# Kernel tuning notes

Hardware: AMD Instinct MI355X
Metric: run time of the kernel (lower is better)

Reference implementation:

```python
"""Hybrid decoder trunk: DEPTH layers, each a single pre-RMSNorm mixer sub-layer with two
parallel causal token-mixer branches (gated short convolution, multi-scale retention).
The branches are merged with per-channel sigmoid gates (Griffin-style) and one output
projection, then added to the residual stream. A final RMSNorm closes the trunk.

Inputs:  x (BATCH, SEQ, D_MODEL) float32 plus per-layer weights (leading DEPTH axis).
Output:  (BATCH, SEQ, D_MODEL).
"""
import jax, jax.numpy as jnp
from jax import lax
import numpy as np

D_MODEL = 1024
BATCH = 4
SEQ = 4096
DEPTH = 2

CONV_WIDTH = 3
D_CONV = D_MODEL
RET_HEADS = 4
RET_QK_DIM = D_MODEL // RET_HEADS
RET_V_DIM = 2 * D_MODEL // RET_HEADS
D_RET_QK = RET_HEADS * RET_QK_DIM
D_RET_V = RET_HEADS * RET_V_DIM
CHUNK = 128
ROPE_BASE = 10000.0
EPS = 1e-6
SPLITS = (D_CONV, D_CONV, D_CONV, D_CONV, D_RET_QK, D_RET_QK, D_RET_V, D_RET_V, D_MODEL, D_MODEL)
D_IN = sum(SPLITS)


def rmsnorm(x, g):
    xf = x.astype(jnp.float32)
    y = xf * lax.rsqrt(jnp.mean(xf * xf, axis=-1, keepdims=True) + EPS)
    return (y * g.astype(jnp.float32)).astype(x.dtype)


def short_conv_branch(b_gate, c_gate, xv, z, conv_w, conv_b, w_out):
    """y = W_out( silu(z) * B * conv3( C * x ) ), causal depthwise conv over positions."""
    u = c_gate * xv
    u = lax.conv_general_dilated(
        u, conv_w[:, None, :],
        window_strides=(1,), padding=[(CONV_WIDTH - 1, 0)],
        dimension_numbers=('NWC', 'WIO', 'NWC'),
        feature_group_count=D_CONV) + conv_b
    y = b_gate * u * jax.nn.silu(z)
    return y @ w_out


def rotary(t, cos, sin):
    t1, t2 = jnp.split(t, 2, axis=-1)
    c = cos[None, :, None, :]
    s = sin[None, :, None, :]
    return jnp.concatenate([t1 * c - t2 * s, t1 * s + t2 * c], axis=-1)


def retention_branch(q, k, v, z, w_out):
    """Multi-scale retention, chunkwise-recurrent form, per-head decay gamma_h."""
    bsz, seq, _ = q.shape
    n_chunks = seq // CHUNK
    f32 = jnp.float32
    q = q.reshape(bsz, seq, RET_HEADS, RET_QK_DIM).astype(f32)
    k = k.reshape(bsz, seq, RET_HEADS, RET_QK_DIM).astype(f32)
    v = v.reshape(bsz, seq, RET_HEADS, RET_V_DIM).astype(f32)

    pos = jnp.arange(seq, dtype=f32)
    inv_freq = ROPE_BASE ** (-jnp.arange(0, RET_QK_DIM, 2, dtype=f32) / RET_QK_DIM)
    ang = pos[:, None] * inv_freq[None, :]
    cos, sin = jnp.cos(ang), jnp.sin(ang)
    q = rotary(q, cos, sin)
    k = rotary(k, cos, sin) * (RET_QK_DIM ** -0.5)

    log_gamma = jnp.log(1.0 - jnp.exp2(-5.0 - jnp.arange(RET_HEADS, dtype=f32)))
    idx = jnp.arange(CHUNK, dtype=f32)
    rel = idx[:, None] - idx[None, :]
    decay_in = jnp.where(rel[None] >= 0,
                         jnp.exp(jnp.maximum(rel, 0.0)[None] * log_gamma[:, None, None]),
                         0.0)
    xi = jnp.exp((idx + 1.0)[:, None] * log_gamma[None, :])
    zeta = jnp.exp((CHUNK - 1.0 - idx)[:, None] * log_gamma[None, :])
    chunk_decay = jnp.exp(CHUNK * log_gamma)

    qc = q.reshape(bsz, n_chunks, CHUNK, RET_HEADS, RET_QK_DIM)
    kc = k.reshape(bsz, n_chunks, CHUNK, RET_HEADS, RET_QK_DIM)
    vc = v.reshape(bsz, n_chunks, CHUNK, RET_HEADS, RET_V_DIM)

    s = jnp.einsum('bnihd,bnjhd->bnhij', qc, kc) * decay_in[None, None]
    o_in = jnp.einsum('bnhij,bnjhe->bnihe', s, vc)

    def step(state, inp):
        qn, kn, vn = inp
        cross = jnp.einsum('bihd,bhde->bihe', qn, state) * xi[None, :, :, None]
        state = state * chunk_decay[None, :, None, None] + jnp.einsum(
            'bjhd,bjhe->bhde', kn * zeta[None, :, :, None], vn)
        return state, cross

    s0 = jnp.zeros((bsz, RET_HEADS, RET_QK_DIM, RET_V_DIM), f32)
    _, o_cross = lax.scan(step, s0, (jnp.moveaxis(qc, 1, 0), jnp.moveaxis(kc, 1, 0),
                                     jnp.moveaxis(vc, 1, 0)))
    o = (o_in + jnp.moveaxis(o_cross, 0, 1)).reshape(bsz, seq, RET_HEADS, RET_V_DIM)

    o = o * lax.rsqrt(jnp.mean(o * o, axis=-1, keepdims=True) + EPS)
    o = o.reshape(bsz, seq, D_RET_V).astype(z.dtype) * jax.nn.silu(z)
    return o @ w_out


def setup_inputs(seed: int = 0) -> dict:
    key = jax.random.key(seed)
    ks = jax.random.split(key, 10)
    f32 = jnp.float32
    x = jax.random.normal(ks[0], (BATCH, SEQ, D_MODEL), f32)
    norm_g = 1.0 + 0.01 * jax.random.normal(ks[1], (DEPTH, D_MODEL), f32)
    w_in = jax.random.normal(ks[2], (DEPTH, D_MODEL, D_IN), f32) * D_MODEL ** -0.5
    conv_w = jax.random.normal(ks[3], (DEPTH, CONV_WIDTH, D_CONV), f32) * CONV_WIDTH ** -0.5
    conv_b = 0.01 * jax.random.normal(ks[4], (DEPTH, D_CONV), f32)
    w_a_out = jax.random.normal(ks[5], (DEPTH, D_CONV, D_MODEL), f32) * D_CONV ** -0.5
    w_b_out = jax.random.normal(ks[6], (DEPTH, D_RET_V, D_MODEL), f32) * D_RET_V ** -0.5
    w_o = jax.random.normal(ks[7], (DEPTH, D_MODEL, D_MODEL), f32) * D_MODEL ** -0.5
    final_g = 1.0 + 0.01 * jax.random.normal(ks[8], (D_MODEL,), f32)
    return {"x": x, "norm_g": norm_g, "w_in": w_in, "conv_w": conv_w, "conv_b": conv_b,
            "w_a_out": w_a_out, "w_b_out": w_b_out, "w_o": w_o, "final_g": final_g}


def reference(x, norm_g, w_in, conv_w, conv_b, w_a_out, w_b_out, w_o, final_g):
    split_points = list(np.cumsum(SPLITS)[:-1])
    for layer in range(DEPTH):
        h = rmsnorm(x, norm_g[layer])
        proj = h @ w_in[layer]
        b_a, c_a, x_a, z_a, q, k, v, z_b, g_a, g_b = jnp.split(proj, split_points, axis=-1)
        y_a = short_conv_branch(b_a, c_a, x_a, z_a, conv_w[layer], conv_b[layer], w_a_out[layer])
        y_b = retention_branch(q, k, v, z_b, w_b_out[layer])
        merged = jax.nn.sigmoid(g_a) * y_a + jax.nn.sigmoid(g_b) * y_b
        x = x + merged @ w_o[layer]
    return rmsnorm(x, final_g)
```

## Files before the change

kernel.hip:

```cpp
#include <hip/hip_runtime.h>
#include <cstdio>
#include <cstdint>
#ifndef N_LAUNCHES_DEFINED
#endif
namespace pg8 {
#define PG8_LAS __attribute__((address_space(3)))
typedef unsigned short bf16_t;
typedef short bf16x8 __attribute__((ext_vector_type(8)));
typedef float f32x4 __attribute__((ext_vector_type(4)));
typedef unsigned u32x4 __attribute__((ext_vector_type(4)));
constexpr int BM = 256, BK = 64, HALF = 128, HTB = HALF * BK * 2  , STAGE_BYTES = 8 * HTB, NXCD = 8, WGM = 8;

__host__ __device__ __forceinline__ int lds_byte(int r, int c) { const int st = (r >> 4) * 2 + (c >> 5), rr = r & 15, cc = c & 31, ob = rr * 64 + cc * 2; return st * 1024 + (ob ^ (((ob >> 9) & 1) << 5)); }
__host__ __device__ __forceinline__ void stage_rc(int b, int& R, int& C) { const int st = b / 1024, sb = b % 1024, swz = sb ^ (((sb >> 9) & 1) << 5); R = (st >> 1) * 16 + swz / 64; C = (st & 1) * 32 + (swz % 64) / 2; }
__host__ __device__ __forceinline__ int perm32(int rho) { const int n = rho >> 4, i = rho & 15; return 8 * (i >> 2) + 4 * n + (i & 3); }

struct Unit { int pm, pn; };
struct Gemm { const bf16_t* A; const bf16_t* Bt; int M, N, K; };

struct StaticOrder {
    int nM, nN, nwg, G, c;
    __host__ __device__ void init(int M, int N, int G_, int c_) { nM = M / BM; nN = N / BM; nwg = nM * nN; G = G_; c = c_; }
    __host__ __device__ bool next(int i, Unit& u) const {
        const long L = (long)i * G + c; if (L >= nwg) return false;
        int wgid = (int)L; { const int q = nwg / NXCD, r = nwg % NXCD, xcd = wgid % NXCD, off = wgid / NXCD; wgid = (xcd < r ? xcd * (q + 1) : r * (q + 1) + (xcd - r) * q) + off; }
        const int nig = WGM * nN, gid = wgid / nig, fm = gid * WGM, gsz = (nM - fm) < WGM ? (nM - fm) : WGM;
        u.pm = fm + ((wgid % nig) % gsz); u.pn = (wgid % nig) / gsz; return true;
    }
    __device__ __forceinline__ void a_ready(const Unit&) const {}
    __device__ __forceinline__ void done(const Unit&) const {}
};
__device__ __forceinline__ unsigned cvt_pk_bf16(float lo, float hi) { unsigned r; asm volatile("v_cvt_pk_bf16_f32 %0, %1, %2" : "=v"(r) : "v"(lo), "v"(hi)); return r; }
template <class Epi, class Sched, bool ALIGN_EPI = false, bool SP2 = false>
__device__ __forceinline__ void gemm_phase(PG8_LAS unsigned char* lds, const Gemm g, const Sched& S, const Epi& E) {
    int tid_ = threadIdx.x; asm volatile("" : "+v"(tid_));
    const int tid = tid_, wid = __builtin_amdgcn_readfirstlane(tid >> 6), lane = tid & 63, wr = wid >> 2, wc = wid & 3, fr = lane & 15, fq = lane >> 4;
    const int K = g.K, nt = K / BK;
    unsigned voffA[2], voffB[2];
#pragma unroll
    for (int i = 0; i < 2; ++i) { int R, C; stage_rc(tid * 16 + i * 8192, R, C); const int Rb = Epi::PERM ? ((R & ~31) + perm32(R & 31)) : R;
        voffA[i] = (unsigned)(R * K + C) * 2u; voffB[i] = (unsigned)(Rb * K + C) * 2u; }
    const size_t kstep = (size_t)(BK * 2);
    const size_t hstep = (size_t)HALF * K * 2;
    const size_t tstep = 2 * hstep;
    const unsigned ldsw = (unsigned)wid * 1024u;
    const int aoff = lds_byte(wr * 64 + fr, fq * 8), boff = lds_byte(wc * 32 + fr, fq * 8);
#define PG8_SA(b, h) (((b) * 2 + (h)) * HTB)
#define PG8_SB(b, h) ((4 + (b) * 2 + (h)) * HTB)
#define PG8_STAGE(bufoff, gbase, voff) do { _Pragma("unroll") for (int _i = 0; _i < 2; ++_i) \
        __builtin_amdgcn_global_load_lds((const unsigned*)((const char*)(gbase) + (voff)[_i]), (PG8_LAS unsigned*)(lds + (bufoff) + ldsw + _i * 8192), 16, 0, 0); } while (0)
#define PG8_LDA(dst, b, h) do { _Pragma("unroll") for (int m = 0; m < 4; ++m) _Pragma("unroll") for (int k = 0; k < 2; ++k) dst[m][k] = *(const PG8_LAS bf16x8*)(lds + PG8_SA(b, h) + aoff + m * 2048 + k * 1024); } while (0)
#define PG8_LDB(dst, b, h) do { _Pragma("unroll") for (int n = 0; n < 2; ++n) _Pragma("unroll") for (int k = 0; k < 2; ++k) dst[n][k] = *(const PG8_LAS bf16x8*)(lds + PG8_SB(b, h) + boff + n * 2048 + k * 1024); } while (0)
#define PG8_MMA(ai, bj, At, Bt) do { __builtin_amdgcn_s_setprio(1); _Pragma("unroll") for (int m = 0; m < 4; ++m) _Pragma("unroll") for (int n = 0; n < 2; ++n) _Pragma("unroll") for (int k = 0; k < 2; ++k) \
        acc[ai][bj][m][n] = __builtin_amdgcn_mfma_f32_16x16x32_bf16(Bt[n][k], At[m][k], acc[ai][bj][m][n], 0, 0, 0); __builtin_amdgcn_s_setprio(0); } while (0)
#define PG8_WAIT_V(n) asm volatile("s_waitcnt vmcnt(" #n ")" ::: "memory")
#define PG8_WAIT_L(n) asm volatile("s_waitcnt lgkmcnt(" #n ")" ::: "memory")
#define PG8_BAR __builtin_amdgcn_s_barrier()
// ... 68 lines not shown
#pragma unroll
        for (int a = 0; a < 2; ++a)
#pragma unroll
            for (int b = 0; b < 2; ++b)
#pragma unroll
                for (int m = 0; m < 4; ++m)
#pragma unroll
                    for (int n = 0; n < 2; ++n) acc[a][b][m][n] = (f32x4){0.f, 0.f, 0.f, 0.f};
        cur = nxt; cA = nA; cB = nB; ++ui;
        if constexpr (ALIGN_EPI) { if (wr == 1) PG8_BAR; }
    }
    PG8_WAIT_V(0);
    if constexpr (!ALIGN_EPI) { if (wr == 0) PG8_BAR; }
    PG8_BAR;
    if constexpr (Epi::AFTER_DRAIN) { E.fused(acc, cur, wr, wc, fr, fq, lds, wid, lane); S.done(cur); }
#undef PG8_SA
#undef PG8_SB
#undef PG8_STAGE
#undef PG8_LDA
#undef PG8_LDB
#undef PG8_MMA
#undef PG8_WAIT_V
#undef PG8_WAIT_L
#undef PG8_BAR
#undef PG8_SCHED
}
}

constexpr int BATCH = 4, T = 4096, D = 1024, M = BATCH * T, DIN = 12288, DEPTH = 2, NWAVES = 8;
constexpr int NA = 8192, NB = 4096;
constexpr float EPS = 1e-6f;
#ifndef N_LAUNCHES
#define N_LAUNCHES 1
#endif
constexpr int NPHASES = 1 + 7 * DEPTH;

constexpr size_t MiB = 1u << 20;
constexpr size_t WS_CTL = 0, CTL_ZERO_BYTES = 1 * MiB;
constexpr size_t WS_R1 = 1 * MiB, WS_R2 = 326 * MiB;
constexpr size_t RW_IN = 0, RW_A = 24 * MiB, RW_B = 26 * MiB, RW_O = 30 * MiB;
constexpr size_t WS_COS = 33 * MiB, WS_SIN = 35 * MiB;
constexpr size_t WS_RSTD = 37 * MiB, WS_SSQ = 37 * MiB + 65536;
constexpr size_t WS_XB = 38 * MiB;
constexpr size_t WS_U = 70 * MiB, WS_BZ = 102 * MiB;
constexpr size_t WS_QT = 134 * MiB, WS_KT = 166 * MiB;
constexpr size_t WS_V = 198 * MiB;
constexpr size_t WS_O = 262 * MiB;
constexpr size_t WS_SG = WS_QT;
constexpr size_t WS_YAG = WS_V;
constexpr size_t WS_MG = WS_U;
constexpr size_t WS_END = 358 * MiB;
constexpr int CW_BAR = 4096;

constexpr int RING_BYTES = 131072, LDSCTL_OFF = RING_BYTES, MISC_OFF = LDSCTL_OFF + 320, LDS_BYTES = 147456;

#define GAS __attribute__((address_space(1)))
#define LAS __attribute__((address_space(3)))
typedef unsigned short bf16;
typedef unsigned v4u __attribute__((ext_vector_type(4)));
typedef unsigned v2u __attribute__((ext_vector_type(2)));
typedef float f32x4 __attribute__((ext_vector_type(4)));
typedef float f32x16 __attribute__((ext_vector_type(16)));
typedef short bf16x8 __attribute__((ext_vector_type(8)));
typedef short s16x4 __attribute__((ext_vector_type(4)));
typedef float f32x2_t __attribute__((ext_vector_type(2)));
typedef __bf16 bf16x2_t __attribute__((ext_vector_type(2)));
typedef GAS unsigned gu32;
#define LDS_WAIT() asm volatile("s_waitcnt lgkmcnt(0)" ::: "memory")
#define MFMA32(a, b, c) __builtin_amdgcn_mfma_f32_32x32x16_bf16((a), (b), (c), 0, 0, 0)

__device__ __forceinline__ unsigned pk2(float lo, float hi) { f32x2_t v = {lo, hi}; bf16x2_t b = __builtin_convertvector(v, bf16x2_t); return __builtin_bit_cast(unsigned, b); }
__device__ __forceinline__ float bf_lo(unsigned u) { return __uint_as_float(u << 16); }
__device__ __forceinline__ float bf_hi(unsigned u) { return __uint_as_float(u & 0xffff0000u); }
__device__ __forceinline__ float sigm(float x) { return __builtin_amdgcn_rcpf(1.0f + __expf(-x)); }
__device__ __forceinline__ int crow(int r, int hi) { return (r & 3) + 8 * (r >> 2) + 4 * hi; }
__device__ __forceinline__ float log2_gamma(int h) { return h == 0 ? -0.04580368961312479f : h == 1 ? -0.02272007650008353f : h == 2 ? -0.011315313227834146f : -0.005646563141142063f; }
typedef short v4i16_t __attribute__((ext_vector_type(4)));
__device__ __forceinline__ s16x4 vtr(const LAS char* p) { return __builtin_bit_cast(s16x4, __builtin_amdgcn_ds_read_tr16_b64_v4i16((LAS v4i16_t*)p)); }
__device__ __forceinline__ bf16x8 trpair(const LAS char* p, int hi_off) { const s16x4 lo = vtr(p), hi = vtr(p + hi_off); return (bf16x8){lo[0], lo[1], lo[2], lo[3], hi[0], hi[1], hi[2], hi[3]}; }

using pg8::Unit;
struct EpiA {
    static constexpr bool PERM = false, AFTER_DRAIN = false;
    const float* rstd; const float* cosT; const float* sinT; bf16* U; bf16* BZ; bf16* QT; bf16* KT; bf16* V;
    __device__ __forceinline__ void operator()(const f32x4 (&acc)[2][2][4][2], const Unit& u, int wr, int wc, int fr, int fq) const {
        const int row0 = u.pm * 256 + wr * 64 + fr;
        if (u.pn < 16) {
            const int ch0 = u.pn * 64 + wc * 16 + fq * 4;
#pragma unroll
            for (int ai = 0; ai < 2; ++ai)
#pragma unroll
                for (int m = 0; m < 4; ++m) {
                    const int row = row0 + ai * 128 + m * 16; const float rs = rstd[row];
                    const f32x4 b = acc[ai][0][m][0] * rs, c = acc[ai][0][m][1] * rs, x = acc[ai][1][m][0] * rs, z = acc[ai][1][m][1] * rs;
                    const f32x4 uu = c * x; f32x4 bz;
#pragma unroll
                    for (int j = 0; j < 4; ++j) bz[j] = b[j] * z[j] * sigm(z[j]);
                    v2u w0, w1; w0.x = pk2(uu[0], uu[1]); w0.y = pk2(uu[2], uu[3]); w1.x = pk2(bz[0], bz[1]); w1.y = pk2(bz[2], bz[3]);
                    *(v2u*)(U + (size_t)row * 1024 + ch0) = w0; *(v2u*)(BZ + (size_t)row * 1024 + ch0) = w1;
                    asm volatile("" ::: "memory");
                }
        } else if (u.pn < 24) {
            const int hd = (u.pn - 16) & 3; const bool isk = u.pn >= 20; bf16* dst = isk ? KT : QT;
            const float lg = log2_gamma(hd); const int f0 = wc * 32 + fq * 8;
#pragma unroll
            for (int ai = 0; ai < 2; ++ai)
#pragma unroll
// ... 254 lines not shown
#pragma unroll
        for (int j = 0; j < 4; ++j) xr[64 * j] = v[j] * r * gr[64 * j];
    }
}
__device__ __forceinline__ void rotary_tables(Frame& F, float* cosT, float* sinT) {
    const int gt = F.vcu * (NWAVES * 64) + F.tid, NT = F.G * NWAVES * 64;
    for (int idx = gt; idx < T * 128; idx += NT) {
        const int pos = idx >> 7, f = idx & 127;
        double inv = 1.0, bq = 0.930572040929699;
#pragma unroll
        for (int bit = 0; bit < 7; ++bit) { if ((f >> bit) & 1) inv *= bq; bq *= bq; }
        const double a = (double)pos * inv;
        const double kd = __builtin_rint(a * 0.6366197723675814);
        const double r = (a - kd * 1.5707963267948966) - kd * 6.123233995736766e-17;
        const double r2 = r * r;
        double sp = -1.0 / 355687428096000.0;
        sp = sp * r2 + 1.0 / 1307674368000.0; sp = sp * r2 - 1.0 / 6227020800.0; sp = sp * r2 + 1.0 / 39916800.0; sp = sp * r2 - 1.0 / 362880.0;
        sp = sp * r2 + 1.0 / 5040.0; sp = sp * r2 - 1.0 / 120.0; sp = sp * r2 + 1.0 / 6.0; const double sn = r - r * r2 * sp;
        double cp = 1.0 / 20922789888000.0;
        cp = cp * r2 - 1.0 / 87178291200.0; cp = cp * r2 + 1.0 / 479001600.0; cp = cp * r2 - 1.0 / 3628800.0; cp = cp * r2 + 1.0 / 40320.0;
        cp = cp * r2 - 1.0 / 720.0; cp = cp * r2 + 1.0 / 24.0; cp = cp * r2 - 0.5; const double cs = 1.0 + r2 * cp;
        const int k = (int)kd & 3;
        const double c = (k == 0) ? cs : (k == 1) ? -sn : (k == 2) ? -cs : sn;
        const double s = (k == 0) ? sn : (k == 1) ? cs : (k == 2) ? -sn : -cs;
        cosT[idx] = (float)c; sinT[idx] = (float)s;
    }
}
__device__ __forceinline__ void conv_pass(Frame& F, const bf16* U, bf16* BZ, const float* cw, const float* cb) {
    const int gt = F.vcu * (NWAVES * 64) + F.tid, NT = F.G * NWAVES * 64;
    for (int v = gt; v < M * 128; v += NT) {
        const int row = v >> 7, c8 = (v & 127) * 8, t = row & (T - 1);
        const v4u z4 = {0u, 0u, 0u, 0u};
        const v4u u0 = *(const v4u*)(U + (size_t)row * 1024 + c8);
        const v4u u1 = t >= 1 ? *(const v4u*)(U + (size_t)(row - 1) * 1024 + c8) : z4;
        const v4u u2 = t >= 2 ? *(const v4u*)(U + (size_t)(row - 2) * 1024 + c8) : z4;
        bf16* bp = BZ + (size_t)row * 1024 + c8; const v4u bz = *(const v4u*)bp;
        float w0[8], w1[8], w2[8], bb[8];
        *(f32x4*)&w0[0] = *(const f32x4*)(cw + c8); *(f32x4*)&w0[4] = *(const f32x4*)(cw + c8 + 4);
        *(f32x4*)&w1[0] = *(const f32x4*)(cw + 1024 + c8); *(f32x4*)&w1[4] = *(const f32x4*)(cw + 1024 + c8 + 4);
        *(f32x4*)&w2[0] = *(const f32x4*)(cw + 2048 + c8); *(f32x4*)&w2[4] = *(const f32x4*)(cw + 2048 + c8 + 4);
        *(f32x4*)&bb[0] = *(const f32x4*)(cb + c8); *(f32x4*)&bb[4] = *(const f32x4*)(cb + c8 + 4);
        float y[8];
#pragma unroll
        for (int i = 0; i < 4; ++i) {
            const unsigned a0 = u0[i], a1 = u1[i], a2 = u2[i], bzz = bz[i];
            y[2 * i]     = bf_lo(bzz) * (w0[2 * i] * bf_lo(a2) + w1[2 * i] * bf_lo(a1) + w2[2 * i] * bf_lo(a0) + bb[2 * i]);
            y[2 * i + 1] = bf_hi(bzz) * (w0[2 * i + 1] * bf_hi(a2) + w1[2 * i + 1] * bf_hi(a1) + w2[2 * i + 1] * bf_hi(a0) + bb[2 * i + 1]);
        }
        v4u w; w.x = pk2(y[0], y[1]); w.y = pk2(y[2], y[3]); w.z = pk2(y[4], y[5]); w.w = pk2(y[6], y[7]);
        *(v4u*)bp = w;
    }
}
constexpr int CH_KSTR = 576, CH_VSTR = 64, CH_VOFF = 128 * CH_KSTR;
__device__ __forceinline__ void chain_item(Frame& F, int bh, int sl, const bf16* KT, const bf16* V, bf16* ST) {
    int tid_ = F.tid; asm volatile("" : "+v"(tid_));
    const int b = bh >> 2, h = bh & 3, tid = tid_, lane = tid & 63, w = __builtin_amdgcn_readfirstlane(tid >> 6);
    const int hl = lane >> 5, l31 = lane & 31, q = (lane & 15) >> 2, p = lane & 3, blk = (lane >> 4) & 1;
    LAS char* Kt = (LAS char*)F.lds; LAS char* Vt = Kt + CH_VOFF;
    const float g512 = exp2f(512.0f * log2_gamma(h));
    f32x16 S;
#pragma unroll
    for (int i = 0; i < 16; ++i) S[i] = 0.f;
    bf16* STb = ST + (size_t)bh * 8 * 512 * 256;
    for (int s = 0; s < 8; ++s) {
#pragma unroll
        for (int g = 0; g < 4; ++g) { v2u w2; w2.x = pk2(S[4 * g], S[4 * g + 1]); w2.y = pk2(S[4 * g + 2], S[4 * g + 3]);
            *(v2u*)(STb + ((size_t)s * 512 + sl * 32 + l31) * 256 + w * 32 + 8 * g + 4 * hl) = w2; }
        if (s == 7) break;
        for (int kb = 0; kb < 4; ++kb) {
            const size_t rowbase = (size_t)b * T + s * 512 + kb * 128;
            __syncthreads();
#pragma unroll
            for (int i = 0; i < 8; ++i) { const int id = tid + 512 * i, r = id >> 5, c = id & 31;
                const v4u x = *(const v4u*)(KT + (rowbase + r) * 1024 + h * 256 + c * 8); *(LAS v4u*)(Kt + r * CH_KSTR + c * 16) = x; }
            { const int r = tid >> 2, c = tid & 3; const v4u x = *(const v4u*)(V + (rowbase + r) * 2048 + h * 512 + sl * 32 + c * 8); *(LAS v4u*)(Vt + r * CH_VSTR + c * 16) = x; }
            __syncthreads();
#pragma unroll
            for (int ks = 0; ks < 8; ++ks) {
                const int kr = 16 * ks + 8 * hl + q;
                const bf16x8 A = trpair(Kt + kr * CH_KSTR + 2 * (32 * w + 16 * blk + 4 * p), 4 * CH_KSTR);
                const bf16x8 B = trpair(Vt + kr * CH_VSTR + 2 * (16 * blk + 4 * p), 4 * CH_VSTR);
                S = MFMA32(A, B, S);
            }
        }
#pragma unroll
        for (int i = 0; i < 16; ++i) S[i] *= g512;
    }
}
constexpr int AP_KSTR = 528, AP_VSTR = 1088, AP_VOFF = 64 * AP_KSTR, AP_RED = AP_VOFF + 64 * AP_VSTR;
__device__ __forceinline__ void apply_item(Frame& F, int bh, int r, const bf16* QT, const bf16* KT, const bf16* V, const bf16* ST, bf16* O, float* ssq) {
    int tid_ = F.tid; asm volatile("" : "+v"(tid_));
    const int b = bh >> 2, h = bh & 3, tid = tid_, lane = tid & 63, w = __builtin_amdgcn_readfirstlane(tid >> 6);
    const int hl = lane >> 5, l31 = lane & 31, q = (lane & 15) >> 2, p = lane & 3, blk = (lane >> 4) & 1;
    const int ig = w & 3, dh = w >> 2, s = r >> 2, t0 = r * 128;
    LAS char* Ks = (LAS char*)F.lds; LAS char* Vs = Ks + AP_VOFF; LAS float* red = (LAS float*)(Ks + AP_RED);
    f32x16 acc[8];
#pragma unroll
    for (int mt = 0; mt < 8; ++mt)
#pragma unroll
        for (int i = 0; i < 16; ++i) acc[mt][i] = 0.f;
    const bf16* qrow = QT + ((size_t)b * T + t0 + 32 * ig + l31) * 1024 + h * 256 + 8 * hl;
    for (int rp = 4 * s; rp <= r; ++rp) {
        const bool diag = (rp == r);
        for (int half = 0; half < 2; ++half) {
            const size_t keybase = (size_t)b * T + rp * 128 + half * 64;
            __syncthreads();
#pragma unroll
            for (int i = 0; i < 4; ++i) { const int id = tid + 512 * i, rr = id >> 5, c = id & 31;
                const v4u x = *(const v4u*)(KT + (keybase + rr) * 1024 + h * 256 + c * 8); *(LAS v4u*)(Ks + rr * AP_KSTR + c * 16) = x; }
#pragma unroll
            for (int i = 0; i < 8; ++i) { const int id = tid + 512 * i, rr = id >> 6, c = id & 63;
                const v4u x = *(const v4u*)(V + (keybase + rr) * 2048 + h * 512 + c * 8); *(LAS v4u*)(Vs + rr * AP_VSTR + c * 16) = x; }
            __syncthreads();
            for (int jt = 0; jt < 2; ++jt) {
                const int kt = 2 * half + jt;
                if (diag && kt > ig) continue;
                f32x16 X;
#pragma unroll
                for (int i = 0; i < 16; ++i) X[i] = 0.f;
#pragma unroll
                for (int ks = 0; ks < 16; ++ks) {
                    const bf16x8 A = *(const LAS bf16x8*)(Ks + (32 * jt + l31) * AP_KSTR + (16 * ks + 8 * hl) * 2);
                    const bf16x8 B = *(const bf16x8*)(qrow + 16 * ks);
                    X = MFMA32(A, B, X);
                }
                if (diag && kt == ig) {
#pragma unroll
                    for (int i = 0; i < 16; ++i) if (crow(i, hl) > l31) X[i] = 0.f;
                }
                v4u p0, p1;
                p0.x = pk2(X[0], X[1]); p0.y = pk2(X[2], X[3]); p0.z = pk2(X[4], X[5]); p0.w = pk2(X[6], X[7]);
                p1.x = pk2(X[8], X[9]); p1.y = pk2(X[10], X[11]); p1.z = pk2(X[12], X[13]); p1.w = pk2(X[14], X[15]);
                const bf16x8 P0 = __builtin_bit_cast(bf16x8, p0), P1 = __builtin_bit_cast(bf16x8, p1);
                const LAS char* vb = Vs + (32 * jt + 4 * hl + q) * AP_VSTR + 2 * (256 * dh + 16 * blk + 4 * p);
#pragma unroll
                for (int mt = 0; mt < 8; ++mt) {
                    const bf16x8 A0 = trpair(vb + 64 * mt, 8 * AP_VSTR);
                    const bf16x8 A1 = trpair(vb + 64 * mt + 16 * AP_VSTR, 8 * AP_VSTR);
                    acc[mt] = MFMA32(A0, P0, acc[mt]);
                    acc[mt] = MFMA32(A1, P1, acc[mt]);
                }
            }
        }
    }
    {
        const bf16* stp = ST + ((size_t)(bh * 8 + s) * 512 + 256 * dh + l31) * 256 + 8 * hl;
#pragma unroll 1
        for (int ks = 0; ks < 16; ++ks) {
            const bf16x8 B = *(const bf16x8*)(qrow + 16 * ks);
#pragma unroll
            for (int mt = 0; mt < 8; ++mt) { const bf16x8 A = *(const bf16x8*)(stp + (size_t)mt * 32 * 256 + 16 * ks); acc[mt] = MFMA32(A, B, acc[mt]); }
        }
    }
    float ss = 0.f;
#pragma unroll
    for (int mt = 0; mt < 8; ++mt)
#pragma unroll
        for (int i = 0; i < 16; ++i) ss += acc[mt][i] * acc[mt][i];
    ss += __shfl_xor(ss, 32);
    __syncthreads();
    if (hl == 0) red[dh * 128 + 32 * ig + l31] = ss;
    bf16* orow = O + ((size_t)b * T + t0 + 32 * ig + l31) * 2048 + h * 512 + 256 * dh + 4 * hl;
#pragma unroll
    for (int mt = 0; mt < 8; ++mt)
#pragma unroll
        for (int g = 0; g < 4; ++g) { v2u w2; w2.x = pk2(acc[mt][4 * g], acc[mt][4 * g + 1]); w2.y = pk2(acc[mt][4 * g + 2], acc[mt][4 * g + 3]); *(v2u*)(orow + 32 * mt + 8 * g) = w2; }
    __syncthreads();
    if (tid < 128) ssq[((size_t)b * T + t0 + tid) * 4 + h] = red[tid] + red[128 + tid];
}

struct Args { const float* in[9]; float* out; unsigned char* ws; int ph_lo, ph_hi, li, pad; };
__global__ void __launch_bounds__(NWAVES * 64, 2) fwd_kernel(Args args) {
    extern __shared__ __attribute__((aligned(16))) unsigned char lds[];
    Frame F;
    F.lds = (LAS unsigned char*)lds; F.MISC = (volatile LAS unsigned*)(F.lds + MISC_OFF);
    F.tid = threadIdx.x; F.lane = F.tid & 63; F.wave = __builtin_amdgcn_readfirstlane(F.tid >> 6);
    F.G = gridDim.x; { const int bx = blockIdx.x; F.vcu = (F.G % 8 == 0) ? (bx % 8) * (F.G / 8) + bx / 8 : bx; }
    F.ws = args.ws; F.ctl = (gu32*)(args.ws + WS_CTL); F.out = args.out;
#pragma unroll
    for (int i = 0; i < 9; ++i) F.in[i] = args.in[i];
    for (int u = F.tid; u < (LDS_BYTES - LDSCTL_OFF) / 4; u += NWAVES * 64) ((LAS unsigned*)(F.lds + LDSCTL_OFF))[u] = 0u;
    __syncthreads();
    XcdBarrier bar; bar.bar = (unsigned*)(F.ctl + CW_BAR); bar.x = 0; bar.st = nullptr;
    if (N_LAUNCHES == 1) bar = xcd_barrier_post((unsigned*)(F.ctl + CW_BAR), F.MISC + 8);
    const int lo = args.ph_lo, hi = args.ph_hi;
#define IN(k) (lo <= (k) && (k) < hi)
#define SEAM(k) do { if (IN(k) && IN((k) + 1)) xcd_barrier(bar); } while (0)
#define PHASE_PTRS() unsigned long long z0_ = 0ull; asm volatile("" : "+s"(z0_)); unsigned char* ws = args.ws + z0_; \
    Frame P = F; { int t_ = threadIdx.x; asm volatile("" : "+v"(t_)); P.tid = t_; P.lane = t_ & 63; P.wave = __builtin_amdgcn_readfirstlane(t_ >> 6); } \
    float* cosT = (float*)(ws + WS_COS); float* sinT = (float*)(ws + WS_SIN); float* rstd = (float*)(ws + WS_RSTD); float* ssq = (float*)(ws + WS_SSQ); \
    bf16* XB = (bf16*)(ws + WS_XB); bf16* U = (bf16*)(ws + WS_U); bf16* BZ = (bf16*)(ws + WS_BZ); bf16* QT = (bf16*)(ws + WS_QT); bf16* KT = (bf16*)(ws + WS_KT); \
    bf16* V = (bf16*)(ws + WS_V); bf16* O = (bf16*)(ws + WS_O); bf16* SG = (bf16*)(ws + WS_SG); float* YAG = (float*)(ws + WS_YAG); bf16* MG = (bf16*)(ws + WS_MG); \
    unsigned char* RW = ws + ((l & 1) ? WS_R2 : WS_R1); unsigned char* RS = ws + ((l & 1) ? WS_R1 : WS_R2); bf16* ST = (bf16*)RS; \
    (void)cosT; (void)sinT; (void)rstd; (void)ssq; (void)XB; (void)U; (void)BZ; (void)QT; (void)KT; (void)V; (void)O; (void)SG; (void)YAG; (void)MG; (void)RW; (void)RS; (void)ST

    if (IN(0)) {
        const int l = 0; PHASE_PTRS();
        convert_layer(P, 0, ws + WS_R1);
        rotary_tables(P, cosT, sinT);
        rownorm(P, args.in[0], XB, rstd);
    }
    SEAM(0);
#pragma unroll 1
    for (int l = 0; l < DEPTH; ++l) {
        const int pb = 1 + 7 * l;
        if (IN(pb + 0)) {
            PHASE_PTRS();
            pg8::Gemm g{XB, (const bf16*)(RW + RW_IN), M, NA, D}; pg8::StaticOrder S; S.init(M, NA, F.G, (int)blockIdx.x);
            EpiA E{rstd, cosT, sinT, U, BZ, QT, KT, V};
            pg8::gemm_phase<EpiA, pg8::StaticOrder, true, true>(F.lds, g, S, E);
        }
        SEAM(pb + 0);
        if (IN(pb + 1)) {
            PHASE_PTRS();
            if (F.G == 256) chain_item(P, F.vcu >> 4, F.vcu & 15, KT, V, ST);
            else for (int it = F.vcu; it < 256; it += F.G) chain_item(P, it >> 4, it & 15, KT, V, ST);
            conv_pass(P, U, BZ, args.in[3] + (size_t)l * 3 * D, args.in[4] + (size_t)l * D);
        }
        SEAM(pb + 1);
        if (IN(pb + 2)) {
            PHASE_PTRS();
            for (int pr = F.vcu; pr < 256; pr += F.G) {
                const int bh = pr >> 4, pi = pr & 15, s = pi >> 1;
                const int ra = (pi & 1) ? 4 * s + 1 : 4 * s + 0, rb = (pi & 1) ? 4 * s + 2 : 4 * s + 3;
#pragma unroll 1
                for (int k = 0; k < 2; ++k) apply_item(P, bh, k == 0 ? rb : ra, QT, KT, V, ST, O, ssq);
            }
        }
        SEAM(pb + 2);
        if (IN(pb + 3)) {
            PHASE_PTRS();
            if (l + 1 < DEPTH) { convert_layer(P, l + 1, RS); __syncthreads(); }
            pg8::Gemm g{XB, (const bf16*)(RW + RW_IN) + (size_t)NA * D, M, NB, D}; pg8::StaticOrder S; S.init(M, NB, F.G, (int)blockIdx.x);
            EpiB E{rstd, ssq, O, SG};
            pg8::gemm_phase<EpiB, pg8::StaticOrder, true, true>(F.lds, g, S, E);
        }
        SEAM(pb + 3);
        if (IN(pb + 4)) {
            PHASE_PTRS();
            { pg8::Gemm g{BZ, (const bf16*)(RW + RW_A), M, D, D}; pg8::StaticOrder S; S.init(M, D, F.G, (int)blockIdx.x);
              EpiYA E{SG, YAG}; pg8::gemm_phase<EpiYA, pg8::StaticOrder, false, true>(F.lds, g, S, E); }
            asm volatile("s_waitcnt vmcnt(0)" ::: "memory"); __syncthreads();
            { pg8::Gemm g{O, (const bf16*)(RW + RW_B), M, D, 2 * D}; pg8::StaticOrder S; S.init(M, D, F.G, (int)blockIdx.x);
              EpiMG E{SG, YAG, MG}; pg8::gemm_phase<EpiMG, pg8::StaticOrder, false, true>(F.lds, g, S, E); }
        }
        SEAM(pb + 4);
        if (IN(pb + 5)) {
            PHASE_PTRS();
            pg8::Gemm g{MG, (const bf16*)(RW + RW_O), M, D, D}; pg8::StaticOrder S; S.init(M, D, F.G, (int)blockIdx.x);
            EpiRes E{(l == 0) ? args.in[0] : (const float*)args.out, args.out}; pg8::gemm_phase<EpiRes, pg8::StaticOrder, false, true>(F.lds, g, S, E);
        }
        SEAM(pb + 5);
        if (IN(pb + 6)) {
            PHASE_PTRS();
            if (l + 1 < DEPTH) rownorm(P, args.out, XB, rstd);
            else final_norm(P, args.out, args.in[8]);
        }
        if (l + 1 < DEPTH) SEAM(pb + 6);
    }
#undef IN
#undef SEAM
}

extern "C" void kernel_launch(void* const* d_in, const int* in_sizes, int n_in, void* d_out, int out_size, void* d_ws, size_t ws_size, hipStream_t stream) {
    static int grid = 0;
    if (grid == 0) {
        if (n_in != 9 || in_sizes[0] != M * D || out_size != M * D || ws_size < WS_END) {
            fprintf(stderr, "kernel_launch: unexpected problem (n_in %d, in0 %d, out %d, ws %zu; need ws >= %zu); nothing launched\n", n_in, n_in > 0 ? in_sizes[0] : -1, out_size, ws_size, (size_t)WS_END); grid = -1; return; }
        int dev = 0, cus = 0, per_cu = 0;
        if (hipGetDevice(&dev) != hipSuccess || hipDeviceGetAttribute(&cus, hipDeviceAttributeMultiprocessorCount, dev) != hipSuccess) { grid = -1; return; }
        if (hipFuncSetAttribute((const void*)fwd_kernel, hipFuncAttributeMaxDynamicSharedMemorySize, LDS_BYTES) != hipSuccess) { fprintf(stderr, "kernel_launch: hipFuncSetAttribute failed\n"); grid = -1; return; }
        if (hipOccupancyMaxActiveBlocksPerMultiprocessor(&per_cu, (const void*)fwd_kernel, NWAVES * 64, LDS_BYTES) != hipSuccess || per_cu < 1) { fprintf(stderr, "kernel_launch: occupancy query says %d blocks per CU; nothing launched\n", per_cu); (void)hipGetLastError(); grid = -1; return; }
        grid = cus;
    }
    if (grid < 0) return;
    if (hipMemsetAsync((char*)d_ws + WS_CTL, 0, CTL_ZERO_BYTES, stream) != hipSuccess) return;
    Args a{};
    for (int i = 0; i < 9; ++i) a.in[i] = (const float*)d_in[i];
    a.out = (float*)d_out; a.ws = (unsigned char*)d_ws;
    if (N_LAUNCHES == 1) {
        a.ph_lo = 0; a.ph_hi = NPHASES; a.li = 0;
        hipLaunchKernelGGL(fwd_kernel, dim3(grid), dim3(NWAVES * 64), LDS_BYTES, stream, a);
    } else {
        for (int li = 0; li < NPHASES; ++li) { a.ph_lo = li; a.ph_hi = li + 1; a.li = li; hipLaunchKernelGGL(fwd_kernel, dim3(grid), dim3(NWAVES * 64), LDS_BYTES, stream, a); }
    }
}
```

Baseline: 2.094 ms.

## Register-prefetch retention chain/apply tiles, fuse conv into chain, stage Q/state in LDS

The retention chain loop now prefetches the next K/V tile into registers while the current tile is in LDS. When the grid has 256 blocks, it also interleaves the short-conv elementwise pass into the same loop to hide its memory traffic behind MFMA work. The apply kernel stages Q and the chunk state in LDS instead of reading them from global per MFMA, double-buffers K/V via registers, and writes output through LDS as coalesced 16-byte rows. LDS ring size grows to fit the new map, which may affect occupancy. A REP_PH compile-time debug repeat macro is also added and is off by default.

```diff
diff --git a/kernel.hip b/kernel.hip
--- a/kernel.hip
+++ b/kernel.hip
@@ -1,8 +1,6 @@
 #include <hip/hip_runtime.h>
 #include <cstdio>
 #include <cstdint>
-#ifndef N_LAUNCHES_DEFINED
-#endif
 namespace pg8 {
 #define PG8_LAS __attribute__((address_space(3)))
 typedef unsigned short bf16_t;
@@ -177,7 +175,7 @@
 constexpr size_t WS_END = 358 * MiB;
 constexpr int CW_BAR = 4096;
 
-constexpr int RING_BYTES = 131072, LDSCTL_OFF = RING_BYTES, MISC_OFF = LDSCTL_OFF + 320, LDS_BYTES = 147456;
+constexpr int RING_BYTES = 147456, LDSCTL_OFF = RING_BYTES, MISC_OFF = LDSCTL_OFF + 320, LDS_BYTES = RING_BYTES + 1024;
 
 #define GAS __attribute__((address_space(1)))
 #define LAS __attribute__((address_space(3)))
@@ -538,104 +536,179 @@
     }
 }
 constexpr int CH_KSTR = 576, CH_VSTR = 64, CH_VOFF = 128 * CH_KSTR;
-__device__ __forceinline__ void chain_item(Frame& F, int bh, int sl, const bf16* KT, const bf16* V, bf16* ST) {
+__device__ __forceinline__ void conv_one(int v, const bf16* U, bf16* BZ, const float* cw, const float* cb) {
+    const int row = v >> 7, c8 = (v & 127) * 8, t = row & (T - 1);
+    const v4u z4 = {0u, 0u, 0u, 0u};
+    const v4u u0 = *(const v4u*)(U + (size_t)row * 1024 + c8);
+    const v4u u1 = t >= 1 ? *(const v4u*)(U + (size_t)(row - 1) * 1024 + c8) : z4;
+    const v4u u2 = t >= 2 ? *(const v4u*)(U + (size_t)(row - 2) * 1024 + c8) : z4;
+    bf16* bp = BZ + (size_t)row * 1024 + c8; const v4u bz = *(const v4u*)bp;
+    float w0[8], w1[8], w2[8], bb[8];
+    *(f32x4*)&w0[0] = *(const f32x4*)(cw + c8); *(f32x4*)&w0[4] = *(const f32x4*)(cw + c8 + 4);
+    *(f32x4*)&w1[0] = *(const f32x4*)(cw + 1024 + c8); *(f32x4*)&w1[4] = *(const f32x4*)(cw + 1024 + c8 + 4);
+    *(f32x4*)&w2[0] = *(const f32x4*)(cw + 2048 + c8); *(f32x4*)&w2[4] = *(const f32x4*)(cw + 2048 + c8 + 4);
+    *(f32x4*)&bb[0] = *(const f32x4*)(cb + c8); *(f32x4*)&bb[4] = *(const f32x4*)(cb + c8 + 4);
+    float y[8];
+#pragma unroll
+    for (int i = 0; i < 4; ++i) {
+        const unsigned a0 = u0[i], a1 = u1[i], a2 = u2[i], bzz = bz[i];
+        y[2 * i]     = bf_lo(bzz) * (w0[2 * i] * bf_lo(a2) + w1[2 * i] * bf_lo(a1) + w2[2 * i] * bf_lo(a0) + bb[2 * i]);
+        y[2 * i + 1] = bf_hi(bzz) * (w0[2 * i + 1] * bf_hi(a2) + w1[2 * i + 1] * bf_hi(a1) + w2[2 * i + 1] * bf_hi(a0) + bb[2 * i + 1]);
+    }
+    v4u w; w.x = pk2(y[0], y[1]); w.y = pk2(y[2], y[3]); w.z = pk2(y[4], y[5]); w.w = pk2(y[6], y[7]);
+    *(v4u*)bp = w;
+}
+template <bool CONV>
+__device__ __forceinline__ void chain_item(Frame& F, int bh, int sl, const bf16* KT, const bf16* V, bf16* ST, const bf16* U, bf16* BZ, const float* cw, const float* cb) {
     int tid_ = F.tid; asm volatile("" : "+v"(tid_));
     const int b = bh >> 2, h = bh & 3, tid = tid_, lane = tid & 63, w = __builtin_amdgcn_readfirstlane(tid >> 6);
     const int hl = lane >> 5, l31 = lane & 31, q = (lane & 15) >> 2, p = lane & 3, blk = (lane >> 4) & 1;
     LAS char* Kt = (LAS char*)F.lds; LAS char* Vt = Kt + CH_VOFF;
     const float g512 = exp2f(512.0f * log2_gamma(h));
+    const int gt = F.vcu * (NWAVES * 64) + tid, NT = F.G * NWAVES * 64;
     f32x16 S;
 #pragma unroll
     for (int i = 0; i < 16; ++i) S[i] = 0.f;
-    bf16* STb = ST + (size_t)bh * 8 * 512 * 256;
-    for (int s = 0; s < 8; ++s) {
-#pragma unroll
-        for (int g = 0; g < 4; ++g) { v2u w2; w2.x = pk2(S[4 * g], S[4 * g + 1]); w2.y = pk2(S[4 * g + 2], S[4 * g + 3]);
-            *(v2u*)(STb + ((size_t)s * 512 + sl * 32 + l31) * 256 + w * 32 + 8 * g + 4 * hl) = w2; }
-        if (s == 7) break;
-        for (int kb = 0; kb < 4; ++kb) {
-            const size_t rowbase = (size_t)b * T + s * 512 + kb * 128;
-            __syncthreads();
-#pragma unroll
-            for (int i = 0; i < 8; ++i) { const int id = tid + 512 * i, r = id >> 5, c = id & 31;
-                const v4u x = *(const v4u*)(KT + (rowbase + r) * 1024 + h * 256 + c * 8); *(LAS v4u*)(Kt + r * CH_KSTR + c * 16) = x; }
-            { const int r = tid >> 2, c = tid & 3; const v4u x = *(const v4u*)(V + (rowbase + r) * 2048 + h * 512 + sl * 32 + c * 8); *(LAS v4u*)(Vt + r * CH_VSTR + c * 16) = x; }
-            __syncthreads();
-#pragma unroll
-            for (int ks = 0; ks < 8; ++ks) {
-                const int kr = 16 * ks + 8 * hl + q;
-                const bf16x8 A = trpair(Kt + kr * CH_KSTR + 2 * (32 * w + 16 * blk + 4 * p), 4 * CH_KSTR);
-                const bf16x8 B = trpair(Vt + kr * CH_VSTR + 2 * (16 * blk + 4 * p), 4 * CH_VSTR);
-                S = MFMA32(A, B, S);
-            }
-        }
-#pragma unroll
-        for (int i = 0; i < 16; ++i) S[i] *= g512;
-    }
-}
-constexpr int AP_KSTR = 528, AP_VSTR = 1088, AP_VOFF = 64 * AP_KSTR, AP_RED = AP_VOFF + 64 * AP_VSTR;
+    bf16* STb = ST + (size_t)bh * 8 * 512 * 256 + ((size_t)sl * 32 + l31) * 256 + w * 32 + 4 * hl;
+    const bf16* kg = KT + ((size_t)b * T + (tid >> 5)) * 1024 + h * 256 + (tid & 31) * 8;
+    const bf16* vg = V + ((size_t)b * T + (tid >> 2)) * 2048 + h * 512 + sl * 32 + (tid & 3) * 8;
+    LAS char* kl = Kt + (tid >> 5) * CH_KSTR + (tid & 31) * 16;
+    LAS char* vl = Vt + (tid >> 2) * CH_VSTR + (tid & 3) * 16;
+    v4u kr[8], vr;
+#pragma unroll
+    for (int i = 0; i < 8; ++i) kr[i] = *(const v4u*)(kg + (size_t)i * 16 * 1024);
+    vr = *(const v4u*)vg;
+#pragma unroll
+    for (int g = 0; g < 4; ++g) { v2u w2; w2.x = 0u; w2.y = 0u; *(v2u*)(STb + 8 * g) = w2; }
+#pragma unroll 1
+    for (int it = 0; it < 28; ++it) {
+        __syncthreads();
+#pragma unroll
+        for (int i = 0; i < 8; ++i) *(LAS v4u*)(kl + i * 16 * CH_KSTR) = kr[i];
+        *(LAS v4u*)vl = vr;
+        if (it + 1 < 28) {
+#pragma unroll
+            for (int i = 0; i < 8; ++i) kr[i] = *(const v4u*)(kg + (size_t)(it + 1) * 128 * 1024 + (size_t)i * 16 * 1024);
+            vr = *(const v4u*)(vg + (size_t)(it + 1) * 128 * 2048);
+        }
+        if (CONV && it < 16) conv_one(gt + NT * it, U, BZ, cw, cb);
+        __syncthreads();
+#pragma unroll
+        for (int ks = 0; ks < 8; ++ks) {
+            const int kr_ = 16 * ks + 8 * hl + q;
+            const bf16x8 A = trpair(Kt + kr_ * CH_KSTR + 2 * (32 * w + 16 * blk + 4 * p), 4 * CH_KSTR);
+            const bf16x8 B = trpair(Vt + kr_ * CH_VSTR + 2 * (16 * blk + 4 * p), 4 * CH_VSTR);
+            S = MFMA32(A, B, S);
+        }
+        if ((it & 3) == 3) {
+#pragma unroll
+            for (int i = 0; i < 16; ++i) S[i] *= g512;
+            const int s1 = (it >> 2) + 1;
+#pragma unroll
+            for (int g = 0; g < 4; ++g) { v2u w2; w2.x = pk2(S[4 * g], S[4 * g + 1]); w2.y = pk2(S[4 * g + 2], S[4 * g + 3]); *(v2u*)(STb + (size_t)s1 * 512 * 256 + 8 * g) = w2; }
+        }
+    }
+}
+constexpr int AP_STR = 528, AP_VSTR = 1088, AP_KOFF = 128 * AP_STR, AP_VOFF = AP_KOFF + 32 * AP_STR, AP_SOFF = AP_KOFF, AP_RED = 8 * 32 * AP_STR;
+static_assert(AP_VOFF + 32 * AP_VSTR <= RING_BYTES && AP_SOFF + 64 * AP_STR <= RING_BYTES && AP_RED + 1024 <= RING_BYTES, "apply LDS map");
 __device__ __forceinline__ void apply_item(Frame& F, int bh, int r, const bf16* QT, const bf16* KT, const bf16* V, const bf16* ST, bf16* O, float* ssq) {
     int tid_ = F.tid; asm volatile("" : "+v"(tid_));
     const int b = bh >> 2, h = bh & 3, tid = tid_, lane = tid & 63, w = __builtin_amdgcn_readfirstlane(tid >> 6);
     const int hl = lane >> 5, l31 = lane & 31, q = (lane & 15) >> 2, p = lane & 3, blk = (lane >> 4) & 1;
     const int ig = w & 3, dh = w >> 2, s = r >> 2, t0 = r * 128;
-    LAS char* Ks = (LAS char*)F.lds; LAS char* Vs = Ks + AP_VOFF; LAS float* red = (LAS float*)(Ks + AP_RED);
+    LAS char* Qs = (LAS char*)F.lds; LAS char* Ks = Qs + AP_KOFF; LAS char* Vs = Qs + AP_VOFF; LAS char* Ss = Qs + AP_SOFF; LAS float* red = (LAS float*)(Qs + AP_RED);
     f32x16 acc[8];
 #pragma unroll
     for (int mt = 0; mt < 8; ++mt)
 #pragma unroll
         for (int i = 0; i < 16; ++i) acc[mt][i] = 0.f;
-    const bf16* qrow = QT + ((size_t)b * T + t0 + 32 * ig + l31) * 1024 + h * 256 + 8 * hl;
-    for (int rp = 4 * s; rp <= r; ++rp) {
-        const bool diag = (rp == r);
-        for (int half = 0; half < 2; ++half) {
-            const size_t keybase = (size_t)b * T + rp * 128 + half * 64;
+    const int ntile = 4 * (r - 4 * s + 1), dtile0 = 4 * (r - 4 * s);
+    const size_t key0 = (size_t)b * T + s * 512;
+    const bf16* kg = KT + (key0 + (tid >> 5)) * 1024 + h * 256 + (tid & 31) * 8;
+    const bf16* vg = V + (key0 + (tid >> 6)) * 2048 + h * 512 + (tid & 63) * 8;
+    LAS char* kl = Ks + (tid >> 5) * AP_STR + (tid & 31) * 16;
+    LAS char* vl = Vs + (tid >> 6) * AP_VSTR + (tid & 63) * 16;
+    v4u kr[2], vr[4];
+#pragma unroll
+    for (int i = 0; i < 2; ++i) kr[i] = *(const v4u*)(kg + (size_t)i * 16 * 1024);
+#pragma unroll
+    for (int i = 0; i < 4; ++i) vr[i] = *(const v4u*)(vg + (size_t)i * 8 * 2048);
+    __syncthreads();
+    {
+        const bf16* qg = QT + ((size_t)b * T + t0 + (tid >> 5)) * 1024 + h * 256 + (tid & 31) * 8;
+        v4u qr[8];
+#pragma unroll
+        for (int i = 0; i < 8; ++i) qr[i] = *(const v4u*)(qg + (size_t)i * 16 * 1024);
+#pragma unroll
+        for (int i = 0; i < 8; ++i) *(LAS v4u*)(Qs + ((tid >> 5) + 16 * i) * AP_STR + (tid & 31) * 16) = qr[i];
+    }
+    const LAS char* qb = Qs + (32 * ig + l31) * AP_STR + 16 * hl;
+    const LAS char* ka = Ks + l31 * AP_STR + 16 * hl;
+    const LAS char* vb = Vs + (4 * hl + q) * AP_VSTR + 2 * (256 * dh + 16 * blk + 4 * p);
+#pragma unroll 1
+    for (int tl = 0; tl < ntile; ++tl) {
+        __syncthreads();
+#pragma unroll
+        for (int i = 0; i < 2; ++i) *(LAS v4u*)(kl + i * 16 * AP_STR) = kr[i];
+#pragma unroll
+        for (int i = 0; i < 4; ++i) *(LAS v4u*)(vl + i * 8 * AP_VSTR) = vr[i];
+        if (tl + 1 < ntile) {
+#pragma unroll
+            for (int i = 0; i < 2; ++i) kr[i] = *(const v4u*)(kg + (size_t)(tl + 1) * 32 * 1024 + (size_t)i * 16 * 1024);
+#pragma unroll
+            for (int i = 0; i < 4; ++i) vr[i] = *(const v4u*)(vg + (size_t)(tl + 1) * 32 * 2048 + (size_t)i * 8 * 2048);
+        }
+        __syncthreads();
+        const int kt = tl - dtile0;
+        if (kt > ig) continue;
+        f32x16 X;
+#pragma unroll
+        for (int i = 0; i < 16; ++i) X[i] = 0.f;
+#pragma unroll
+        for (int ks = 0; ks < 16; ++ks) {
+            const bf16x8 A = *(const LAS bf16x8*)(ka + 32 * ks);
+            const bf16x8 B = *(const LAS bf16x8*)(qb + 32 * ks);
+            X = MFMA32(A, B, X);
+        }
+        if (kt == ig) {
+#pragma unroll
+            for (int i = 0; i < 16; ++i) if (crow(i, hl) > l31) X[i] = 0.f;
+        }
+        v4u p0, p1;
+        p0.x = pk2(X[0], X[1]); p0.y = pk2(X[2], X[3]); p0.z = pk2(X[4], X[5]); p0.w = pk2(X[6], X[7]);
+        p1.x = pk2(X[8], X[9]); p1.y = pk2(X[10], X[11]); p1.z = pk2(X[12], X[13]); p1.w = pk2(X[14], X[15]);
+        const bf16x8 P0 = __builtin_bit_cast(bf16x8, p0), P1 = __builtin_bit_cast(bf16x8, p1);
+#pragma unroll
+        for (int mt = 0; mt < 8; ++mt) {
+            const bf16x8 A0 = trpair(vb + 64 * mt, 8 * AP_VSTR);
+            const bf16x8 A1 = trpair(vb + 64 * mt + 16 * AP_VSTR, 8 * AP_VSTR);
+            acc[mt] = MFMA32(A0, P0, acc[mt]);
+            acc[mt] = MFMA32(A1, P1, acc[mt]);
+        }
+    }
+    {
+        const bf16* sg = ST + (size_t)(bh * 8 + s) * 512 * 256;
+        const int srow = tid >> 5, sc = tid & 31;
+        v4u sr[4];
+#pragma unroll
+        for (int i = 0; i < 4; ++i) { const int rho = srow + 16 * i; sr[i] = *(const v4u*)(sg + ((size_t)(256 * (rho >> 5) + (rho & 31))) * 256 + sc * 8); }
+        const LAS char* sa = Ss + (32 * dh + l31) * AP_STR + 16 * hl;
+#pragma unroll
+        for (int mt = 0; mt < 8; ++mt) {
             __syncthreads();
 #pragma unroll
-            for (int i = 0; i < 4; ++i) { const int id = tid + 512 * i, rr = id >> 5, c = id & 31;
-                const v4u x = *(const v4u*)(KT + (keybase + rr) * 1024 + h * 256 + c * 8); *(LAS v4u*)(Ks + rr * AP_KSTR + c * 16) = x; }
-#pragma unroll
-            for (int i = 0; i < 8; ++i) { const int id = tid + 512 * i, rr = id >> 6, c = id & 63;
-                const v4u x = *(const v4u*)(V + (keybase + rr) * 2048 + h * 512 + c * 8); *(LAS v4u*)(Vs + rr * AP_VSTR + c * 16) = x; }
+            for (int i = 0; i < 4; ++i) *(LAS v4u*)(Ss + (srow + 16 * i) * AP_STR + sc * 16) = sr[i];
+            if (mt + 1 < 8) {
+#pragma unroll
+                for (int i = 0; i < 4; ++i) { const int rho = srow + 16 * i; sr[i] = *(const v4u*)(sg + ((size_t)(256 * (rho >> 5) + 32 * (mt + 1) + (rho & 31))) * 256 + sc * 8); }
+            }
             __syncthreads();
-            for (int jt = 0; jt < 2; ++jt) {
-                const int kt = 2 * half + jt;
-                if (diag && kt > ig) continue;
-                f32x16 X;
-#pragma unroll
-                for (int i = 0; i < 16; ++i) X[i] = 0.f;
-#pragma unroll
-                for (int ks = 0; ks < 16; ++ks) {
-                    const bf16x8 A = *(const LAS bf16x8*)(Ks + (32 * jt + l31) * AP_KSTR + (16 * ks + 8 * hl) * 2);
-                    const bf16x8 B = *(const bf16x8*)(qrow + 16 * ks);
-                    X = MFMA32(A, B, X);
-                }
-                if (diag && kt == ig) {
-#pragma unroll
-                    for (int i = 0; i < 16; ++i) if (crow(i, hl) > l31) X[i] = 0.f;
-                }
-                v4u p0, p1;
-                p0.x = pk2(X[0], X[1]); p0.y = pk2(X[2], X[3]); p0.z = pk2(X[4], X[5]); p0.w = pk2(X[6], X[7]);
-                p1.x = pk2(X[8], X[9]); p1.y = pk2(X[10], X[11]); p1.z = pk2(X[12], X[13]); p1.w = pk2(X[14], X[15]);
-                const bf16x8 P0 = __builtin_bit_cast(bf16x8, p0), P1 = __builtin_bit_cast(bf16x8, p1);
-                const LAS char* vb = Vs + (32 * jt + 4 * hl + q) * AP_VSTR + 2 * (256 * dh + 16 * blk + 4 * p);
-#pragma unroll
-                for (int mt = 0; mt < 8; ++mt) {
-                    const bf16x8 A0 = trpair(vb + 64 * mt, 8 * AP_VSTR);
-                    const bf16x8 A1 = trpair(vb + 64 * mt + 16 * AP_VSTR, 8 * AP_VSTR);
-                    acc[mt] = MFMA32(A0, P0, acc[mt]);
-                    acc[mt] = MFMA32(A1, P1, acc[mt]);
-                }
+#pragma unroll
+            for (int ks = 0; ks < 16; ++ks) {
+                const bf16x8 A = *(const LAS bf16x8*)(sa + 32 * ks);
+                const bf16x8 B = *(const LAS bf16x8*)(qb + 32 * ks);
+                acc[mt] = MFMA32(A, B, acc[mt]);
             }
-        }
-    }
-    {
-        const bf16* stp = ST + ((size_t)(bh * 8 + s) * 512 + 256 * dh + l31) * 256 + 8 * hl;
-#pragma unroll 1
-        for (int ks = 0; ks < 16; ++ks) {
-            const bf16x8 B = *(const bf16x8*)(qrow + 16 * ks);
-#pragma unroll
-            for (int mt = 0; mt < 8; ++mt) { const bf16x8 A = *(const bf16x8*)(stp + (size_t)mt * 32 * 256 + 16 * ks); acc[mt] = MFMA32(A, B, acc[mt]); }
         }
     }
     float ss = 0.f;
@@ -646,15 +719,19 @@
     ss += __shfl_xor(ss, 32);
     __syncthreads();
     if (hl == 0) red[dh * 128 + 32 * ig + l31] = ss;
-    bf16* orow = O + ((size_t)b * T + t0 + 32 * ig + l31) * 2048 + h * 512 + 256 * dh + 4 * hl;
+    LAS char* Tw = Qs + w * (32 * AP_STR);
 #pragma unroll
     for (int mt = 0; mt < 8; ++mt)
 #pragma unroll
-        for (int g = 0; g < 4; ++g) { v2u w2; w2.x = pk2(acc[mt][4 * g], acc[mt][4 * g + 1]); w2.y = pk2(acc[mt][4 * g + 2], acc[mt][4 * g + 3]); *(v2u*)(orow + 32 * mt + 8 * g) = w2; }
+        for (int g = 0; g < 4; ++g) { v2u w2; w2.x = pk2(acc[mt][4 * g], acc[mt][4 * g + 1]); w2.y = pk2(acc[mt][4 * g + 2], acc[mt][4 * g + 3]);
+            *(LAS v2u*)(Tw + l31 * AP_STR + (32 * mt + 8 * g + 4 * hl) * 2) = w2; }
     __syncthreads();
+    bf16* og = O + ((size_t)b * T + t0 + 32 * ig) * 2048 + h * 512 + 256 * dh;
+#pragma unroll
+    for (int i = 0; i < 16; ++i) { const int id = lane + 64 * i, row = id >> 5, c = id & 31;
+        const v4u x = *(const LAS v4u*)(Tw + row * AP_STR + c * 16); *(v4u*)(og + (size_t)row * 2048 + c * 8) = x; }
     if (tid < 128) ssq[((size_t)b * T + t0 + tid) * 4 + h] = red[tid] + red[128 + tid];
 }
-
 struct Args { const float* in[9]; float* out; unsigned char* ws; int ph_lo, ph_hi, li, pad; };
 __global__ void __launch_bounds__(NWAVES * 64, 2) fwd_kernel(Args args) {
     extern __shared__ __attribute__((aligned(16))) unsigned char lds[];
@@ -672,6 +749,11 @@
     const int lo = args.ph_lo, hi = args.ph_hi;
 #define IN(k) (lo <= (k) && (k) < hi)
 #define SEAM(k) do { if (IN(k) && IN((k) + 1)) xcd_barrier(bar); } while (0)
+#ifndef REP_PH
+#define REP_PH -1
+#endif
+#define REPEAT(k) for (int rep = 0, nrep = (l == 0 && REP_PH == (k)) ? 2 : 1; rep < nrep; ++rep)
+#define REPBAR() do { if (rep) xcd_barrier(bar); } while (0)
 #define PHASE_PTRS() unsigned long long z0_ = 0ull; asm volatile("" : "+s"(z0_)); unsigned char* ws = args.ws + z0_; \
     Frame P = F; { int t_ = threadIdx.x; asm volatile("" : "+v"(t_)); P.tid = t_; P.lane = t_ & 63; P.wave = __builtin_amdgcn_readfirstlane(t_ >> 6); } \
     float* cosT = (float*)(ws + WS_COS); float* sinT = (float*)(ws + WS_SIN); float* rstd = (float*)(ws + WS_RSTD); float* ssq = (float*)(ws + WS_SSQ); \
@@ -690,22 +772,23 @@
 #pragma unroll 1
     for (int l = 0; l < DEPTH; ++l) {
         const int pb = 1 + 7 * l;
-        if (IN(pb + 0)) {
-            PHASE_PTRS();
+        if (IN(pb + 0)) REPEAT(0) {
+            REPBAR(); PHASE_PTRS();
             pg8::Gemm g{XB, (const bf16*)(RW + RW_IN), M, NA, D}; pg8::StaticOrder S; S.init(M, NA, F.G, (int)blockIdx.x);
             EpiA E{rstd, cosT, sinT, U, BZ, QT, KT, V};
             pg8::gemm_phase<EpiA, pg8::StaticOrder, true, true>(F.lds, g, S, E);
         }
         SEAM(pb + 0);
-        if (IN(pb + 1)) {
-            PHASE_PTRS();
-            if (F.G == 256) chain_item(P, F.vcu >> 4, F.vcu & 15, KT, V, ST);
-            else for (int it = F.vcu; it < 256; it += F.G) chain_item(P, it >> 4, it & 15, KT, V, ST);
-            conv_pass(P, U, BZ, args.in[3] + (size_t)l * 3 * D, args.in[4] + (size_t)l * D);
+        if (IN(pb + 1)) REPEAT(1) {
+            REPBAR(); PHASE_PTRS();
+            const float* cw = args.in[3] + (size_t)l * 3 * D; const float* cb = args.in[4] + (size_t)l * D;
+            if (F.G == 256 && nrep == 1) chain_item<true>(P, F.vcu >> 4, F.vcu & 15, KT, V, ST, U, BZ, cw, cb);
+            else { for (int it = F.vcu; it < 256; it += F.G) chain_item<false>(P, it >> 4, it & 15, KT, V, ST, U, BZ, cw, cb);
+                   if (rep == nrep - 1) conv_pass(P, U, BZ, cw, cb); }
         }
         SEAM(pb + 1);
-        if (IN(pb + 2)) {
-            PHASE_PTRS();
+        if (IN(pb + 2)) REPEAT(2) {
+            REPBAR(); PHASE_PTRS();
             for (int pr = F.vcu; pr < 256; pr += F.G) {
                 const int bh = pr >> 4, pi = pr & 15, s = pi >> 1;
                 const int ra = (pi & 1) ? 4 * s + 1 : 4 * s + 0, rb = (pi & 1) ? 4 * s + 2 : 4 * s + 3;
@@ -722,8 +805,8 @@
             pg8::gemm_phase<EpiB, pg8::StaticOrder, true, true>(F.lds, g, S, E);
         }
         SEAM(pb + 3);
-        if (IN(pb + 4)) {
-            PHASE_PTRS();
+        if (IN(pb + 4)) REPEAT(4) {
+            REPBAR(); PHASE_PTRS();
             { pg8::Gemm g{BZ, (const bf16*)(RW + RW_A), M, D, D}; pg8::StaticOrder S; S.init(M, D, F.G, (int)blockIdx.x);
               EpiYA E{SG, YAG}; pg8::gemm_phase<EpiYA, pg8::StaticOrder, false, true>(F.lds, g, S, E); }
             asm volatile("s_waitcnt vmcnt(0)" ::: "memory"); __syncthreads();
@@ -731,14 +814,14 @@
               EpiMG E{SG, YAG, MG}; pg8::gemm_phase<EpiMG, pg8::StaticOrder, false, true>(F.lds, g, S, E); }
         }
         SEAM(pb + 4);
-        if (IN(pb + 5)) {
-            PHASE_PTRS();
+        if (IN(pb + 5)) REPEAT(5) {
+            REPBAR(); PHASE_PTRS();
             pg8::Gemm g{MG, (const bf16*)(RW + RW_O), M, D, D}; pg8::StaticOrder S; S.init(M, D, F.G, (int)blockIdx.x);
             EpiRes E{(l == 0) ? args.in[0] : (const float*)args.out, args.out}; pg8::gemm_phase<EpiRes, pg8::StaticOrder, false, true>(F.lds, g, S, E);
         }
         SEAM(pb + 5);
-        if (IN(pb + 6)) {
-            PHASE_PTRS();
+        if (IN(pb + 6)) REPEAT(6) {
+            REPBAR(); PHASE_PTRS();
             if (l + 1 < DEPTH) rownorm(P, args.out, XB, rstd);
             else final_norm(P, args.out, args.in[8]);
         }
```

New measurement: 1.705 ms. 18.6% less time.
